# Kernel optimization log

Hardware: AMD Instinct MI355X
Metric: run time of the kernel (lower is better)

Reference implementation:

```python
import math
import jax
import jax.numpy as jnp
from jax import lax

D_MODEL = 1024
BATCH = 4
SEQ = 4096
DEPTH = 4

GRID_W = 64
CTX_LEN = 256
N_MOD = 9
MACARON = 0.5
ALPHA = (2 * DEPTH) ** 0.25
BETA = (8 * DEPTH) ** -0.25
LN_EPS = 1e-5
RMS_EPS = 1e-6
F_TINY = 1e-20
FFN_HIDDEN = 2816

HG_DK = 128
HG_DV = 128
HG_HEADS = (D_MODEL // 2) // HG_DV
HG_K = HG_HEADS * HG_DK
HG_V = HG_HEADS * HG_DV
HG_CHUNK = 64
POOL_WINDOWS = (2, 4, 8, 16)
POOL_GROUPS = 4
POOL_WIDTH = D_MODEL // 2
POOL_GC = POOL_WIDTH // POOL_GROUPS
EVEN_SIZES = (HG_K, HG_V, HG_V, HG_K, HG_K, POOL_WIDTH)
EVEN_IN = sum(EVEN_SIZES)
EVEN_SPLITS = tuple(sum(EVEN_SIZES[:i + 1]) for i in range(len(EVEN_SIZES) - 1))
EVEN_MIX = HG_V + POOL_WIDTH

DA_HD = 64
DA_VD = 2 * DA_HD
DA_HEADS = D_MODEL // DA_VD
DA_QK = DA_HEADS * 2 * DA_HD
ODD_IN = 2 * DA_QK + DA_HEADS * DA_VD
ODD_MIX = DA_HEADS * DA_VD
Q_BLOCK = 128
ROPE_BASE = 10000.0
ROPE_AXIS = DA_HD // 2

N_EVEN = (DEPTH + 1) // 2
N_ODD = DEPTH // 2


def layer_norm(x, g, b):
    xf = x.astype(jnp.float32)
    mu = jnp.mean(xf, axis=-1, keepdims=True)
    xc = xf - mu
    var = jnp.mean(xc * xc, axis=-1, keepdims=True)
    y = xc * lax.rsqrt(var + LN_EPS) * g.astype(jnp.float32) + b.astype(jnp.float32)
    return y.astype(x.dtype)


def rms_norm(x, w):
    xf = x.astype(jnp.float32)
    y = xf * lax.rsqrt(jnp.mean(xf * xf, axis=-1, keepdims=True) + RMS_EPS)
    return (y * w.astype(jnp.float32)).astype(x.dtype)


def modulate(x, shift, scale):
    return x * (1.0 + scale) + shift


def swiglu(h, w_in, w_out):
    a, b = jnp.split(h @ w_in, 2, axis=-1)
    return (jax.nn.silu(a) * b) @ w_out


def ffn_substep(x, mods, w_in, w_out, g, b):
    shift, scale, gate = mods
    y = swiglu(modulate(x, shift, scale), w_in, w_out)
    return layer_norm(ALPHA * x + MACARON * gate * y, g, b)


def to_heads(a, hd):
    bsz, n, _ = a.shape
    return a.reshape(bsz, n, -1, hd).transpose(0, 2, 1, 3)


def from_heads(a):
    bsz, nh, n, hd = a.shape
    return a.transpose(0, 2, 1, 3).reshape(bsz, n, nh * hd)


def gla_chunk_scan(q, k, v, log_f, s0):
    bsz, nh, t, _ = q.shape
    dv = v.shape[-1]
    n = t // HG_CHUNK

    def to_chunks(a):
        return jnp.moveaxis(a.reshape(bsz, nh, n, HG_CHUNK, a.shape[-1]), 2, 0)

    causal = jnp.tril(jnp.ones((HG_CHUNK, HG_CHUNK), dtype=bool))

    def step(s, inp):
        qi, ki, vi, gi = inp
        b = jnp.cumsum(gi.astype(jnp.float32), axis=-2)
        diff = b[..., :, None, :] - b[..., None, :, :]
        decay = jnp.where(causal[:, :, None], jnp.exp(jnp.minimum(diff, 0.0)), 0.0)
        scores = jnp.einsum('bhtd,bhsd,bhtsd->bhts', qi, ki, decay)
        o = (jnp.einsum('bhts,bhsv->bhtv', scores, vi)
             + jnp.einsum('bhtd,bhdv->bhtv', qi * jnp.exp(b), s))
        b_last = b[..., -1:, :]
        s_new = (jnp.exp(b_last[..., 0, :])[..., None] * s
                 + jnp.einsum('bhsd,bhsv->bhdv', ki * jnp.exp(b_last - b), vi))
        return s_new, o

    s_fin, o = lax.scan(step, s0, (to_chunks(q), to_chunks(k), to_chunks(v), to_chunks(log_f)))
    o = jnp.moveaxis(o, 0, 2).reshape(bsz, nh, t, dv)
    return o, s_fin


def hgrn2_gates(f_raw, lb):
    z = to_heads(f_raw, HG_DK).astype(jnp.float32)
    lbh = lb.reshape(HG_HEADS, 1, HG_DK)
    f = lbh + (1.0 - lbh) * jax.nn.sigmoid(z)
    log_f = jnp.log(jnp.maximum(f, F_TINY))
    return log_f, 1.0 - f


def hgrn2_bidir(q_c, i_c, f_c, q_l, i_l, f_l, lb):
    flip = lambda a: jnp.flip(a, axis=2)
    bsz = q_c.shape[0]
    zero = jnp.zeros((bsz, HG_HEADS, HG_DK, HG_DV), jnp.float32)
    lf, k = hgrn2_gates(f_c[0], lb[0])
    o_cf, s_cf = gla_chunk_scan(q_c, k, i_c, lf, zero)
    lf, k = hgrn2_gates(f_l[0], lb[0])
    o_lf, _ = gla_chunk_scan(q_l, k, i_l, lf, s_cf)
    lf, k = hgrn2_gates(f_c[1], lb[1])
    o_cb, s_cb = gla_chunk_scan(flip(q_c), flip(k), flip(i_c), flip(lf), zero)
    lf, k = hgrn2_gates(f_l[1], lb[1])
    o_lb, _ = gla_chunk_scan(flip(q_l), flip(k), flip(i_l), flip(lf), s_cb)
    return o_cf + flip(o_cb), o_lf + flip(o_lb)


def multiscale_pool(u, pool_w, pool_scale):
    bsz, n, _ = u.shape
    uf = u.astype(jnp.float32)
    csum = jnp.concatenate([jnp.zeros((bsz, 1, POOL_WIDTH), jnp.float32), jnp.cumsum(uf, axis=1)], axis=1)
    pos = jnp.arange(n)
    groups = []
    for gi, w in enumerate(POOL_WINDOWS):
        lo = jnp.clip(pos - w // 2, 0, n)
        hi = jnp.clip(pos + (w - w // 2), 0, n)
        sl = slice(gi * POOL_GC, (gi + 1) * POOL_GC)
        win_sum = csum[:, hi, sl] - csum[:, lo, sl]
        count = (hi - lo).astype(jnp.float32)[None, :, None]
        groups.append(win_sum / count - uf[:, :, sl])
    pooled = jnp.stack(groups, axis=2)
    y = jnp.einsum('bngc,gcd->bngd', pooled, pool_w.astype(jnp.float32)).reshape(bsz, n, POOL_WIDTH)
    return (y * pool_scale.astype(jnp.float32)).astype(u.dtype)


def hgrn2_pool_mixer(h_lat, h_ctx, w_in, w_out, lb, norm_w, pool_w, pool_scale, need_ctx):
    def split(h):
        q, i, g, f_fw, f_bw, u = jnp.split(h @ w_in, EVEN_SPLITS, axis=-1)
        return to_heads(q, HG_DK) * HG_DK ** -0.5, to_heads(i, HG_DV), g, (f_fw, f_bw), u

    q_l, i_l, g_l, f_l, u_l = split(h_lat)
    q_c, i_c, g_c, f_c, u_c = split(h_ctx)
    o_c, o_l = hgrn2_bidir(q_c, i_c, f_c, q_l, i_l, f_l, lb)

    def readout(o, g, u):
        rec = from_heads(rms_norm(o, norm_w)).astype(u.dtype) * jax.nn.silu(g)
        return jnp.concatenate([rec, multiscale_pool(u, pool_w, pool_scale)], axis=-1) @ w_out

    y_lat = readout(o_l, g_l, u_l)
    y_ctx = readout(o_c, g_c, u_c) if need_ctx else None
    return y_lat, y_ctx


def axial_rope_tables(t):
    rows = t // GRID_W
    row = jnp.repeat(jnp.arange(rows, dtype=jnp.float32), GRID_W)
    col = jnp.tile(jnp.arange(GRID_W, dtype=jnp.float32), rows)
    inv_freq = ROPE_BASE ** (-jnp.arange(0, ROPE_AXIS, 2, dtype=jnp.float32) / ROPE_AXIS)
    ang_r = row[:, None] * inv_freq
    ang_c = col[:, None] * inv_freq
    ang = jnp.concatenate([ang_r, ang_r, ang_c, ang_c], axis=-1)
    return jnp.cos(ang), jnp.sin(ang)


def rotate_half(a):
    a1, a2 = jnp.split(a, 2, axis=-1)
    return jnp.concatenate([-a2, a1], axis=-1)


def apply_axial_rope(a, cos, sin):
    a_r, a_c = jnp.split(a, 2, axis=-1)
    return a * cos + jnp.concatenate([rotate_half(a_r), rotate_half(a_c)], axis=-1) * sin


def lambda_init(layer):
    return 0.8 - 0.6 * math.exp(-0.3 * layer)


def diff_attention_mixer(h_lat, h_ctx, w_in, w_out, lam_vec, sub_w, lam_init, need_ctx):
    bsz, t, _ = h_lat.shape

    def project(h):
        n = h.shape[1]
        q, k, v = jnp.split(h @ w_in, (DA_QK, 2 * DA_QK), axis=-1)
        q = q.reshape(bsz, n, DA_HEADS, 2, DA_HD).transpose(0, 2, 3, 1, 4) * DA_HD ** -0.5
        k = k.reshape(bsz, n, DA_HEADS, 2, DA_HD).transpose(0, 2, 3, 1, 4)
        return q, k, to_heads(v, DA_VD)

    q_l, k_l, v_l = project(h_lat)
    q_c, k_c, v_c = project(h_ctx)
    cos, sin = axial_rope_tables(t)
    q_l = apply_axial_rope(q_l, cos, sin).astype(h_lat.dtype)
    k_l = apply_axial_rope(k_l, cos, sin).astype(h_lat.dtype)
    lv = lam_vec.astype(jnp.float32)
    lam = jnp.exp(jnp.sum(lv[0] * lv[1])) - jnp.exp(jnp.sum(lv[2] * lv[3])) + lam_init

    def diff_attend(q, k, v):
        s = jnp.einsum('bhmqd,bhmkd->bhmqk', q, k).astype(jnp.float32)
        p = jax.nn.softmax(s, axis=-1)
        w = p[:, :, 0] - lam * p[:, :, 1]
        return jnp.einsum('bhqk,bhkv->bhqv', w.astype(v.dtype), v)

    k_all = jnp.concatenate([k_c, k_l], axis=3)
    v_all = jnp.concatenate([v_c, v_l], axis=2)
    n_blk = t // Q_BLOCK
    q_blocks = jnp.moveaxis(q_l.reshape(bsz, DA_HEADS, 2, n_blk, Q_BLOCK, DA_HD), 3, 0)
    o_l = lax.map(lambda qb: diff_attend(qb, k_all, v_all), q_blocks)
    o_l = jnp.moveaxis(o_l, 0, 2).reshape(bsz, DA_HEADS, t, DA_VD)

    def readout(o):
        return from_heads(rms_norm(o, sub_w) * (1.0 - lam_init)) @ w_out

    y_lat = readout(o_l)
    y_ctx = readout(diff_attend(q_c, k_c, v_c)) if need_ctx else None
    return y_lat, y_ctx


def setup_inputs(seed: int = 0) -> dict:
    key = jax.random.key(seed)
    ks = jax.random.split(key, 20)
    D = D_MODEL

    def nrm(k, shape, s):
        return jax.random.normal(k, shape, jnp.float32) * s

    return {
        'x': nrm(ks[0], (BATCH, SEQ, D), 1.0),
        'c': nrm(ks[1], (BATCH, D), 1.0),
        'ctx': nrm(ks[2], (BATCH, CTX_LEN, D), 1.0),
        'c_ctx': nrm(ks[3], (D,), 1.0),
        'w_ada': nrm(ks[4], (DEPTH, D, N_MOD * D), 0.5 * D ** -0.5),
        'b_ada': nrm(ks[5], (DEPTH, N_MOD * D), 0.02),
        'ln_g': 1.0 + nrm(ks[6], (DEPTH, 3, D), 0.02),
        'ln_b': nrm(ks[7], (DEPTH, 3, D), 0.02),
        'w_ffn_in': nrm(ks[8], (DEPTH, 2, D, 2 * FFN_HIDDEN), D ** -0.5),
        'w_ffn_out': nrm(ks[9], (DEPTH, 2, FFN_HIDDEN, D), BETA * FFN_HIDDEN ** -0.5),
        'w_in_even': nrm(ks[10], (N_EVEN, D, EVEN_IN), D ** -0.5),
        'w_out_even': nrm(ks[11], (N_EVEN, EVEN_MIX, D), BETA * EVEN_MIX ** -0.5),
        'hg_lb': nrm(ks[12], (N_EVEN, 2, HG_K), 0.5),
        'hg_norm_w': 1.0 + nrm(ks[13], (N_EVEN, HG_DV), 0.02),
        'pool_w': nrm(ks[14], (N_EVEN, POOL_GROUPS, POOL_GC, POOL_GC), POOL_GC ** -0.5),
        'pool_scale': 1.0 + nrm(ks[15], (N_EVEN, POOL_WIDTH), 0.1),
        'w_in_odd': nrm(ks[16], (N_ODD, D, ODD_IN), D ** -0.5),
        'w_out_odd': nrm(ks[17], (N_ODD, ODD_MIX, D), BETA * ODD_MIX ** -0.5),
        'da_lambda': nrm(ks[18], (N_ODD, 4, DA_HD), 0.1),
        'da_sub_w': 1.0 + nrm(ks[19], (N_ODD, DA_VD), 0.02),
    }


def reference(x, c, ctx, c_ctx, w_ada, b_ada, ln_g, ln_b, w_ffn_in, w_ffn_out,
              w_in_even, w_out_even, hg_lb, hg_norm_w, pool_w, pool_scale,
              w_in_odd, w_out_odd, da_lambda, da_sub_w):
    lb_soft = jax.nn.softmax(hg_lb.astype(jnp.float32), axis=0)
    lb_all = jnp.cumsum(lb_soft, axis=0) - lb_soft[0]
    c_act = jax.nn.silu(c)
# ... rest of the reference not shown
```

## Files before the change

### kernel.hip

```cpp
#include <hip/hip_runtime.h>
#include <hip/hip_cooperative_groups.h>
#include <cstdio>
namespace cg = cooperative_groups;

typedef __attribute__((ext_vector_type(8))) short bf16x8;
typedef __attribute__((ext_vector_type(4))) float f32x4;
typedef unsigned short u16;

#ifndef MULTI_LAUNCH
#define MULTI_LAUNCH 0
#endif

constexpr int D = 1024, NB = 4, SEQ = 4096, CTX = 256, FH = 2816;
constexpr int ML = NB * SEQ, MC = NB * CTX, MT = ML + MC;
constexpr int TK = CTX + SEQ;
constexpr int NCH = TK / 64;
constexpr float ALPHA = 1.6817928305074290f;
constexpr float LOG2E = 1.4426950408889634f;

constexpr size_t al256(size_t x) { return (x + 255) & ~(size_t)255; }
constexpr size_t OFF_WFI = 0;
constexpr size_t OFF_WFO = OFF_WFI + al256((size_t)4 * 2 * 5632 * 1024 * 2);
constexpr size_t OFF_WMI = OFF_WFO + al256((size_t)4 * 2 * 1024 * 2816 * 2);
constexpr size_t OFF_WMO = OFF_WMI + al256((size_t)4 * 3072 * 1024 * 2);
// ... 81 lines not shown
    __syncthreads();
    char* cur = smem + (kt & 1) * 32768;
    if (kt + 1 < nk) {
      char* nxt = smem + ((kt + 1) & 1) * 32768;
#pragma unroll
      for (int i = 0; i < 4; ++i) {
        glds16(ga[i] + (kt + 1) * BK, nxt + (tid + i * 256) * 16);
        glds16(gb[i] + (kt + 1) * BK, nxt + 16384 + (tid + i * 256) * 16);
      }
    }
#pragma unroll
    for (int ks = 0; ks < 2; ++ks) {
      bf16x8 a[4], b[4];
#pragma unroll
      for (int m = 0; m < 4; ++m) a[m] = *(const bf16x8*)(cur + swz128(wr * 64 + m * 16 + fr, ks * 4 + fq));
#pragma unroll
      for (int n = 0; n < 4; ++n) b[n] = *(const bf16x8*)(cur + 16384 + swz128(wc * 64 + n * 16 + fr, ks * 4 + fq));
#pragma unroll
      for (int m = 0; m < 4; ++m)
#pragma unroll
        for (int n = 0; n < 4; ++n) acc[m][n] = mfma16(b[n], a[m], acc[m][n]);
    }
  }
  epi(acc, m0 + wr * 64, n0 + wc * 64, fr, fq);
}

template <class Epi>
__device__ __forceinline__ void gemm_phase(const u16* A, int lda, const u16* Bt, int M, int N, int K, char* smem,
                                           const Epi& epi) {
  const int nM = M / BM, nN = N / BN, ntile = nM * nN;
  constexpr int WGM = 16;
  for (int t = blockIdx.x; t < ntile; t += gridDim.x) {
    int nig = WGM * nN, gid = t / nig, fm = gid * WGM, gsz = min(nM - fm, WGM);
    int pm = fm + (t % nig) % gsz, pn = (t % nig) / gsz;
    gemm_tile(A, lda, Bt, K, K, pm * BM, pn * BN, smem, epi);
  }
}

struct EpiSwiglu {
  u16* hid;
  __device__ __forceinline__ void operator()(f32x4 (&acc)[4][4], int rb, int cb, int fr, int fq) const {
#pragma unroll
    for (int m = 0; m < 4; ++m)
#pragma unroll
      for (int n = 0; n < 4; n += 2) {
        int row = rb + m * 16 + fr, hc = (cb >> 1) + (n >> 1) * 16 + fq * 4;
        uint2 v = {pk2(silu(acc[m][n][0]) * acc[m][n + 1][0], silu(acc[m][n][1]) * acc[m][n + 1][1]),
                   pk2(silu(acc[m][n][2]) * acc[m][n + 1][2], silu(acc[m][n][3]) * acc[m][n + 1][3])};
        *(uint2*)(hid + (size_t)row * FH + hc) = v;
      }
  }
};
struct EpiF32 {
  float* y;
  __device__ __forceinline__ void operator()(f32x4 (&acc)[4][4], int rb, int cb, int fr, int fq) const {
#pragma unroll
    for (int m = 0; m < 4; ++m)
#pragma unroll
      for (int n = 0; n < 4; ++n)
        *(float4*)(y + (size_t)(rb + m * 16 + fr) * D + cb + n * 16 + fq * 4) =
            float4{acc[m][n][0], acc[m][n][1], acc[m][n][2], acc[m][n][3]};
  }
};
struct EpiPool {
  u16* mix; const float* scale; int g;
  __device__ __forceinline__ void operator()(f32x4 (&acc)[4][4], int rb, int cb, int fr, int fq) const {
#pragma unroll
    for (int n = 0; n < 4; ++n) {
      int col = g * 128 + cb + n * 16 + fq * 4;
      float4 sc = *(const float4*)(scale + col);
#pragma unroll
      for (int m = 0; m < 4; ++m) {
        uint2 v = {pk2(acc[m][n][0] * sc.x, acc[m][n][1] * sc.y), pk2(acc[m][n][2] * sc.z, acc[m][n][3] * sc.w)};
        *(uint2*)(mix + (size_t)(rb + m * 16 + fr) * D + 512 + col) = v;
      }
    }
  }
};
__device__ __forceinline__ void store_vt(u16* vt, int nh, f32x4 (&acc)[4][4], int rb, int fcol0, int fr, int fq) {
#pragma unroll
  for (int m = 0; m < 4; ++m) {
    int row = rb + m * 16 + fr, b, pos;
    row_bpos(row, b, pos);
#pragma unroll
    for (int n = 0; n < 4; ++n) {
      int fc = fcol0 + n * 16 + fq * 4, h = fc >> 7, f = fc & 127;
      u16* o = vt + ((size_t)((b * nh + h) * 128 + f)) * TK + pos;
#pragma unroll
      for (int j = 0; j < 4; ++j) o[(size_t)j * TK] = f2bf(acc[m][n][j]);
    }
  }
}
struct EpiProjEven {
  u16* proj; u16* vt;
  __device__ __forceinline__ void operator()(f32x4 (&acc)[4][4], int rb, int cb, int fr, int fq) const {
    if (cb >= 512 && cb < 1024) { store_vt(vt, 4, acc, rb, cb - 512, fr, fq); return; }
    const float sc = (cb < 512) ? 0.08838834764831845f : 1.f;
#pragma unroll
    for (int m = 0; m < 4; ++m)
#pragma unroll
      for (int n = 0; n < 4; ++n) {
        uint2 v = {pk2(acc[m][n][0] * sc, acc[m][n][1] * sc), pk2(acc[m][n][2] * sc, acc[m][n][3] * sc)};
        *(uint2*)(proj + (size_t)(rb + m * 16 + fr) * 3072 + cb + n * 16 + fq * 4) = v;
      }
  }
};
struct EpiProjOdd {
  u16* proj; u16* vt; const float* rope;
  __device__ __forceinline__ void operator()(f32x4 (&acc)[4][4], int rb, int cb, int fr, int fq) const {
    if (cb >= 2048) { store_vt(vt, 8, acc, rb, cb - 2048, fr, fq); return; }
    const float sc = (cb < 1024) ? 0.125f * LOG2E : 1.f;
#pragma unroll
    for (int m = 0; m < 4; ++m) {
      int row = rb + m * 16 + fr;
      f32x4 v0 = acc[m][0], v1 = acc[m][1], v2 = acc[m][2], v3 = acc[m][3];
      if (row < ML) {
        int t = row & 4095, pr = t >> 6, pc = t & 63;
        const float* rr = rope + (pr * 16 + fq * 4) * 2;
        const float* rc = rope + (pc * 16 + fq * 4) * 2;
        float4 r0 = *(const float4*)rr, r1 = *(const float4*)(rr + 4), c0 = *(const float4*)rc, c1 = *(const float4*)(rc + 4);
        float cs[4] = {r0.x, r0.z, r1.x, r1.z}, sn[4] = {r0.y, r0.w, r1.y, r1.w};
        float cs2[4] = {c0.x, c0.z, c1.x, c1.z}, sn2[4] = {c0.y, c0.w, c1.y, c1.w};
#pragma unroll
        for (int j = 0; j < 4; ++j) {
          float a0 = v0[j] * cs[j] - v1[j] * sn[j], a1 = v1[j] * cs[j] + v0[j] * sn[j];
          float a2 = v2[j] * cs2[j] - v3[j] * sn2[j], a3 = v3[j] * cs2[j] + v2[j] * sn2[j];
          v0[j] = a0; v1[j] = a1; v2[j] = a2; v3[j] = a3;
        }
      }
      u16* o = proj + (size_t)row * 3072 + cb + fq * 4;
      *(uint2*)(o) = uint2{pk2(v0[0] * sc, v0[1] * sc), pk2(v0[2] * sc, v0[3] * sc)};
      *(uint2*)(o + 16) = uint2{pk2(v1[0] * sc, v1[1] * sc), pk2(v1[2] * sc, v1[3] * sc)};
      *(uint2*)(o + 32) = uint2{pk2(v2[0] * sc, v2[1] * sc), pk2(v2[2] * sc, v2[3] * sc)};
      *(uint2*)(o + 48) = uint2{pk2(v3[0] * sc, v3[1] * sc), pk2(v3[2] * sc, v3[3] * sc)};
    }
  }
};

__device__ __forceinline__ void convert_tile(const float* __restrict__ src, int K, int N, u16* __restrict__ dst, int tile,
                                             bool swiglu, char* smem) {
  float* t = (float*)smem;
  const int tid = get_tid();
  const int nN = N / 64, nt = tile % nN, kt = tile / nN, k0 = kt * 64, n0 = nt * 64;
  __syncthreads();
#pragma unroll
  for (int i = 0; i < 16; ++i) {
    int k = (tid >> 6) + 4 * i, n = tid & 63;
    t[k * 65 + n] = src[(size_t)(k0 + k) * N + n0 + n];
  }
  __syncthreads();
#pragma unroll
  for (int i = 0; i < 8; ++i) {
    int n = (tid >> 5) + 8 * i, k2 = (tid & 31) * 2;
    int c = n0 + n, nr = c;
    if (swiglu) nr = (c < FH) ? (32 * (c >> 4) + (c & 15)) : (32 * ((c - FH) >> 4) + 16 + ((c - FH) & 15));
    *(unsigned*)(dst + (size_t)nr * K + k0 + k2) = pk2(t[k2 * 65 + n], t[(k2 + 1) * 65 + n]);
  }
}

__device__ void phase_prep(const P& p, char* smem) {
  const int tid = get_tid();
  constexpr int N_ADA = 576, N_TR = 4 * 5248 + 32;
  for (int item = blockIdx.x; item < N_ADA + N_TR + 1; item += gridDim.x) {
    if (item < N_ADA) {
      float* act = (float*)smem;
      float* red = (float*)(smem + 20480);
      const int l = item / 144, cb = (item % 144) * 64;
      __syncthreads();
      for (int i = tid; i < 5120; i += 256) {
        int r = i >> 10, k = i & 1023;
        float v = r < 4 ? p.c[r * 1024 + k] : p.c_ctx[k];
        act[i] = silu(v);
      }
      __syncthreads();
      const int tx = tid & 63, kg = tid >> 6;
      float a0 = 0, a1 = 0, a2 = 0, a3 = 0, a4 = 0;
      const float* w = p.w_ada + ((size_t)l * 1024 + kg * 256) * 9216 + cb + tx;
#pragma unroll 8
      for (int k = 0; k < 256; ++k) {
        float wv = w[(size_t)k * 9216];
        int kk = kg * 256 + k;
        a0 += act[kk] * wv; a1 += act[1024 + kk] * wv; a2 += act[2048 + kk] * wv; a3 += act[3072 + kk] * wv;
        a4 += act[4096 + kk] * wv;
      }
      red[(kg * 5 + 0) * 64 + tx] = a0; red[(kg * 5 + 1) * 64 + tx] = a1; red[(kg * 5 + 2) * 64 + tx] = a2;
      red[(kg * 5 + 3) * 64 + tx] = a3; red[(kg * 5 + 4) * 64 + tx] = a4;
      __syncthreads();
      for (int i = tid; i < 320; i += 256) {
        int r = i >> 6, x = i & 63;
        float s = red[(0 * 5 + r) * 64 + x] + red[(1 * 5 + r) * 64 + x] + red[(2 * 5 + r) * 64 + x] + red[(3 * 5 + r) * 64 + x];
        ((float*)(p.ws + OFF_MODS))[(size_t)(l * 5 + r) * 9216 + cb + x] = s + p.b_ada[l * 9216 + cb + x];
      }
    } else if (item < N_ADA + N_TR) {
      int idx = item - N_ADA;
      if (idx < 4 * 5248) {
        int l = idx / 5248, r = idx % 5248;
        if (r < 2816) {
          int f = r / 1408, tile = r % 1408;
          convert_tile(p.w_ffn_in + (size_t)(l * 2 + f) * 1024 * 5632, 1024, 5632,
                       (u16*)(p.ws + OFF_WFI) + (size_t)(l * 2 + f) * 5632 * 1024, tile, true, smem);
        } else if (r < 4224) {
          int f = (r - 2816) / 704, tile = (r - 2816) % 704;
          convert_tile(p.w_ffn_out + (size_t)(l * 2 + f) * 2816 * 1024, 2816, 1024,
                       (u16*)(p.ws + OFF_WFO) + (size_t)(l * 2 + f) * 1024 * 2816, tile, false, smem);
        } else if (r < 4992) {
          const float* src = (l & 1) ? p.w_in_odd + (size_t)(l >> 1) * 1024 * 3072 : p.w_in_even + (size_t)(l >> 1) * 1024 * 3072;
          convert_tile(src, 1024, 3072, (u16*)(p.ws + OFF_WMI) + (size_t)l * 3072 * 1024, r - 4224, false, smem);
        } else {
          const float* src = (l & 1) ? p.w_out_odd + (size_t)(l >> 1) * 1024 * 1024 : p.w_out_even + (size_t)(l >> 1) * 1024 * 1024;
          convert_tile(src, 1024, 1024, (u16*)(p.ws + OFF_WMO) + (size_t)l * 1024 * 1024, r - 4992, false, smem);
        }
      } else {
        int i2 = idx - 4 * 5248, eg = i2 >> 2, tile = i2 & 3;
        convert_tile(p.pool_w + (size_t)eg * 128 * 128, 128, 128, (u16*)(p.ws + OFF_WPL) + (size_t)eg * 128 * 128, tile, false, smem);
      }
    } else {
      float* LB = (float*)(p.ws + OFF_LB);
      for (int i = tid; i < 1024; i += 256) {
        float a0 = p.hg_lb[i], a1 = p.hg_lb[1024 + i];
        float mx = fmaxf(a0, a1), e0 = __expf(a0 - mx), e1 = __expf(a1 - mx);
        LB[i] = 0.f;
        LB[1024 + i] = e1 / (e0 + e1);
      }
      if (tid < 2) {
        const float* lv = p.da_lambda + tid * 256;
        float s0 = 0, s1 = 0;
        for (int i = 0; i < 64; ++i) { s0 += lv[i] * lv[64 + i]; s1 += lv[128 + i] * lv[192 + i]; }
        float li = 0.8f - 0.6f * expf(-0.3f * (float)(2 * tid + 1));
        ((float*)(p.ws + OFF_LAM))[tid] = expf(s0) - expf(s1) + li;
      }
      float* rope = (float*)(p.ws + OFF_ROPE);
      for (int i = tid; i < 1024; i += 256) {
        int pos = i >> 4, fi = i & 15;
        float inv = exp2f(-(float)fi * (13.287712379549449f / 16.f));
        float ang = (float)pos * inv;
        float k = rintf(ang * 0.15915494309189535f);
        float r = fmaf(-k, 6.28125f, ang);
        r = fmaf(-k, 1.9353071795864769e-3f, r);
        rope[i * 2] = cosf(r);
        rope[i * 2 + 1] = sinf(r);
      }
    }
  }
}

__device__ void phase_rows(const P& p, int mode, int l, int sub, int M, bool final_out) {
  const int tid = get_tid(), lane = tid & 63, wid = tid >> 6;
  float* X = (float*)(p.ws + OFF_X);
  const float* Y = (const float*)(p.ws + OFF_Y);
  u16* H = (u16*)(p.ws + OFF_H);
  const float* MODS = (const float*)(p.ws + OFF_MODS);
  int nl, si;
  if (mode == 0) { nl = 0; si = 0; }
  else if (sub == 0) { nl = l; si = 3; }
  else if (sub == 1) { nl = l; si = 6; }
  else { nl = l + 1; si = 0; }
  const float gs = (sub == 1) ? 1.f : 0.5f;
  for (int row = blockIdx.x * 4 + wid; row < M; row += gridDim.x * 4) {
    const int mr = mod_row(row);
    float v[16];
    if (mode == 0) {
      const float* src = row < ML ? p.x + (size_t)row * D : p.ctx + (size_t)(row - ML) * D;
#pragma unroll
      for (int i = 0; i < 4; ++i) {
        float4 t = *(const float4*)(src + i * 256 + lane * 4);
        v[i * 4] = t.x; v[i * 4 + 1] = t.y; v[i * 4 + 2] = t.z; v[i * 4 + 3] = t.w;
      }
    } else {
      const float* gate = MODS + (size_t)(l * 5 + mr) * 9216 + (2 + 3 * sub) * 1024;
      float s = 0.f;
#pragma unroll
      for (int i = 0; i < 4; ++i) {
        int c = i * 256 + lane * 4;
        float4 xv = *(const float4*)(X + (size_t)row * D + c), yv = *(const float4*)(Y + (size_t)row * D + c);
        float4 gv = *(const float4*)(gate + c);
        v[i * 4] = ALPHA * xv.x + gs * gv.x * yv.x; v[i * 4 + 1] = ALPHA * xv.y + gs * gv.y * yv.y;
        v[i * 4 + 2] = ALPHA * xv.z + gs * gv.z * yv.z; v[i * 4 + 3] = ALPHA * xv.w + gs * gv.w * yv.w;
        s += v[i * 4] + v[i * 4 + 1] + v[i * 4 + 2] + v[i * 4 + 3];
      }
#pragma unroll
      for (int o = 1; o < 64; o <<= 1) s = xor_sum(s, o);
      const float mu = s * (1.f / 1024.f);
      float q = 0.f;
#pragma unroll
      for (int i = 0; i < 16; ++i) { v[i] -= mu; q += v[i] * v[i]; }
#pragma unroll
      for (int o = 1; o < 64; o <<= 1) q = xor_sum(q, o);
      const float rstd = rsqrtf(q * (1.f / 1024.f) + 1e-5f);
      const float* lg = p.ln_g + (size_t)(l * 3 + sub) * D;
      const float* lbp = p.ln_b + (size_t)(l * 3 + sub) * D;
#pragma unroll
      for (int i = 0; i < 4; ++i) {
        int c = i * 256 + lane * 4;
        float4 g4 = *(const float4*)(lg + c), b4 = *(const float4*)(lbp + c);
        v[i * 4] = v[i * 4] * rstd * g4.x + b4.x; v[i * 4 + 1] = v[i * 4 + 1] * rstd * g4.y + b4.y;
        v[i * 4 + 2] = v[i * 4 + 2] * rstd * g4.z + b4.z; v[i * 4 + 3] = v[i * 4 + 3] * rstd * g4.w + b4.w;
      }
    }
    if (final_out) {
#pragma unroll
      for (int i = 0; i < 4; ++i)
        *(float4*)(p.out + (size_t)row * D + i * 256 + lane * 4) = float4{v[i * 4], v[i * 4 + 1], v[i * 4 + 2], v[i * 4 + 3]};
      continue;
    }
    const float* sh = MODS + (size_t)(nl * 5 + mr) * 9216 + si * 1024;
#pragma unroll
    for (int i = 0; i < 4; ++i) {
      int c = i * 256 + lane * 4;
      *(float4*)(X + (size_t)row * D + c) = float4{v[i * 4], v[i * 4 + 1], v[i * 4 + 2], v[i * 4 + 3]};
      float4 s4 = *(const float4*)(sh + c), c4 = *(const float4*)(sh + 1024 + c);
      uint2 hv = {pk2(v[i * 4] * (1.f + c4.x) + s4.x, v[i * 4 + 1] * (1.f + c4.y) + s4.y),
                  pk2(v[i * 4 + 2] * (1.f + c4.z) + s4.z, v[i * 4 + 3] * (1.f + c4.w) + s4.w)};
      *(uint2*)(H + (size_t)row * D + c) = hv;
    }
  }
}

__device__ void phase_attn(const P& p, int l, char* smem) {
  const int tid = get_tid(), lane = tid & 63, w = tid >> 6, fr = lane & 15, fq = lane >> 4;
  const u16* PROJ = (const u16*)(p.ws + OFF_PROJ);
  const u16* VT = (const u16*)(p.ws + OFF_VT);
  u16* MIX = (u16*)(p.ws + OFF_MIX);
  const float lam = ((const float*)(p.ws + OFF_LAM))[l >> 1];
  const float lam_init = 0.8f - 0.6f * expf(-0.3f * (float)l);
  const float* subw = p.da_sub_w + (l >> 1) * 128;
  const int n_items = (l == 3) ? 2048 : 2176;
  for (int item = blockIdx.x; item < n_items; item += gridDim.x) {
    int b, h, qrow0, nkt;
    if (item < 2048) { b = item >> 9; h = (item >> 6) & 7; qrow0 = b * 4096 + (item & 63) * 64; nkt = 68; }
    else { int it = item - 2048; b = it >> 5; h = (it >> 2) & 7; qrow0 = ML + b * 256 + (it & 3) * 64; nkt = 4; }
    bf16x8 qf[2][2];
    {
      const u16* qp = PROJ + (size_t)(qrow0 + w * 16 + fr) * 3072 + h * 128 + fq * 8;
#pragma unroll
      for (int m = 0; m < 2; ++m)
#pragma unroll
        for (int ks = 0; ks < 2; ++ks) qf[m][ks] = *(const bf16x8*)(qp + m * 64 + ks * 32);
    }
    f32x4 O[2][8];
#pragma unroll
    for (int m = 0; m < 2; ++m)
#pragma unroll
      for (int v = 0; v < 8; ++v) O[m][v] = f32x4{0.f, 0.f, 0.f, 0.f};
    float mrun[2] = {-1e30f, -1e30f}, lsum[2] = {0.f, 0.f};
    const u16* vbase = VT + (size_t)((b * 8 + h) * 128) * TK;
    auto stage = [&](int kt, char* buf) {
      const int krow0 = kt < 4 ? ML + b * 256 + kt * 64 : b * 4096 + (kt - 4) * 64;
#pragma unroll
      for (int i = 0; i < 4; ++i) {
        int q = tid + i * 256;
        int key = q >> 4, ch = (q & 15) ^ (key & 15);
        glds16(PROJ + (size_t)(krow0 + key) * 3072 + 1024 + h * 128 + ch * 8, buf + q * 16);
        int dv = q >> 3, c2 = (q & 7) ^ ((dv >> 1) & 7);
        glds16(vbase + (size_t)dv * TK + kt * 64 + c2 * 8, buf + 16384 + q * 16);
      }
    };
    __syncthreads();
    stage(0, smem);
    for (int kt = 0; kt < nkt; ++kt) {
      __syncthreads();
      char* cur = smem + (kt & 1) * 32768;
      if (kt + 1 < nkt) stage(kt + 1, smem + ((kt + 1) & 1) * 32768);
      bf16x8 pb[2][2];
#pragma unroll
      for (int m = 0; m < 2; ++m) {
        f32x4 s[4];
// ... 115 lines not shown
#pragma unroll
    for (int n = 0; n < 4; ++n) acc[m][n] = f32x4{0.f, 0.f, 0.f, 0.f};
  const u16* vb = IT + (size_t)((b * 4 + h) * 128) * TK + pos0;
#pragma unroll
  for (int ks = 0; ks < 2; ++ks) {
    bf16x8 a[4], bb[4];
#pragma unroll
    for (int m = 0; m < 4; ++m) a[m] = *(const bf16x8*)(vb + (size_t)(wr * 64 + m * 16 + fr) * TK + ks * 32 + fq * 8);
#pragma unroll
    for (int n = 0; n < 4; ++n) bb[n] = *(const bf16x8*)(smem + swz128(wc * 64 + n * 16 + fr, ks * 4 + fq));
#pragma unroll
    for (int m = 0; m < 4; ++m)
#pragma unroll
      for (int n = 0; n < 4; ++n) acc[m][n] = mfma16(a[m], bb[n], acc[m][n]);
  }
  float* up = U + (size_t)(seq * NCH + c) * 16384;
#pragma unroll
  for (int m = 0; m < 4; ++m)
#pragma unroll
    for (int n = 0; n < 4; ++n)
#pragma unroll
      for (int j = 0; j < 4; ++j) up[(wr * 64 + m * 16 + fq * 4 + j) * 128 + wc * 64 + n * 16 + fr] = acc[m][n][j];
}

__device__ void pool_item(const P& p, int item) {
  const int tid = get_tid();
  const u16* PROJ = (const u16*)(p.ws + OFF_PROJ);
  u16* PO = (u16*)(p.ws + OFF_POOLED);
  const int ch = tid * 2, g = ch >> 7, w = 2 << g;
  for (int i = 0; i < 32; ++i) {
    const int row = item * 32 + i;
    int base, n, pos;
    if (row < ML) { base = row & ~4095; n = 4096; pos = row & 4095; }
    else { base = ML + ((row - ML) & ~255); n = 256; pos = (row - ML) & 255; }
    const int lo = max(pos - w / 2, 0), hi = min(pos + w - w / 2, n);
    float s0 = 0.f, s1 = 0.f;
    for (int r = lo; r < hi; ++r) {
      unsigned v = *(const unsigned*)(PROJ + (size_t)(base + r) * 3072 + 2560 + ch);
      s0 += bf2f((u16)(v & 0xffff)); s1 += bf2f((u16)(v >> 16));
    }
    unsigned v = *(const unsigned*)(PROJ + (size_t)row * 3072 + 2560 + ch);
    const float ic = 1.f / (float)(hi - lo);
    *(unsigned*)(PO + (size_t)row * 512 + ch) = pk2(s0 * ic - bf2f((u16)(v & 0xffff)), s1 * ic - bf2f((u16)(v >> 16)));
  }
}

__device__ void hg_scan_item(const P& p, int item) {
  float* U = (float*)(p.ws + OFF_U);
  const float* DEC = (const float*)(p.ws + OFF_DEC);
  const int ei = item * 256 + get_tid(), seq = ei >> 14, vd = ei & 16383, d = vd & 127;
  float* up = U + (size_t)seq * NCH * 16384 + vd;
  const float* dp = DEC + (size_t)seq * NCH * 128 + d;
  float s = 0.f;
  for (int c = 0; c < NCH; c += 4) {
    float u0 = up[(size_t)c * 16384], u1 = up[(size_t)(c + 1) * 16384], u2 = up[(size_t)(c + 2) * 16384], u3 = up[(size_t)(c + 3) * 16384];
    float d0 = dp[c * 128], d1 = dp[(c + 1) * 128], d2 = dp[(c + 2) * 128], d3 = dp[(c + 3) * 128];
    up[(size_t)c * 16384] = s; s = d0 * s + u0;
    up[(size_t)(c + 1) * 16384] = s; s = d1 * s + u1;
    up[(size_t)(c + 2) * 16384] = s; s = d2 * s + u2;
    up[(size_t)(c + 3) * 16384] = s; s = d3 * s + u3;
  }
}

__device__ void hg_o_item(const P& p, int e, int item, char* smem) {
  const int tid = get_tid(), lane = tid & 63, w = tid >> 6, fr = lane & 15, fq = lane >> 4;
  const u16* PROJ = (const u16*)(p.ws + OFF_PROJ);
  const u16* IT = (const u16*)(p.ws + OFF_VT);
  const float* S = (const float*)(p.ws + OFF_U);
  const float* LB = (const float*)(p.ws + OFF_LB);
  u16* MIX = (u16*)(p.ws + OFF_MIX);
  const int tc = item % NCH, bh = item / NCH, h = bh & 3, b = bh >> 2;
  int row0, pos0;
  chunk_rows(b, tc, row0, pos0);
  char* qh = smem;
  char* kh = smem + 16384;
  char* vt = smem + 32768;
  float* eref = (float*)(smem + 49152);
  __syncthreads();
  {
    const u16* vb = IT + (size_t)((b * 4 + h) * 128) * TK + pos0;
#pragma unroll
    for (int i = 0; i < 4; ++i) {
      int q = tid + i * 256, dv = q >> 3, c2 = (q & 7) ^ ((dv >> 1) & 7);
      glds16(vb + (size_t)dv * TK + c2 * 8, vt + q * 16);
    }
  }
  f32x4 O[8];
#pragma unroll
  for (int v = 0; v < 8; ++v) O[v] = f32x4{0.f, 0.f, 0.f, 0.f};
  const int d = tid & 127, half = tid >> 7;
  for (int dir = 0; dir < 2; ++dir) {
    const int c = dir ? (tc < 4 ? 3 - tc : 4 + 63 - (tc - 4)) : tc;
    const int seq = (b * 4 + h) * 2 + dir;
    const float lb = LB[(e * 2 + dir) * 512 + h * 128 + d];
    const u16* zp = PROJ + (size_t)row0 * 3072 + 1536 + dir * 512 + h * 128 + d;
    const u16* qp = PROJ + (size_t)row0 * 3072 + h * 128 + d;
    if (dir) __syncthreads();
    float rel = 0.f;
    if (!half) {
#pragma unroll 8
      for (int tau = 31; tau >= 0; --tau) {
        int t = dir ? 63 - tau : tau;
        float f = lb + (1.f - lb) * sigm(bf2f(zp[(size_t)t * 3072]));
        float lf = __logf(fmaxf(f, 1e-20f));
        float q = bf2f(qp[(size_t)t * 3072]);
        int off = swz256(t, d >> 3) + (d & 7) * 2;
        *(u16*)(qh + off) = f2bf(q * __expf(rel));
        *(u16*)(kh + off) = f2bf((1.f - f) * __expf(-rel));
        rel -= lf;
      }
      eref[d] = __expf(-rel);
    } else {
#pragma unroll 8
// ... 103 lines not shown
    if ((++_sp & 255u) == 0u) { if (xb_ld(&(bar)[XB_TMO])) break; if (_sp > XB_SPIN_CAP) { atomicAdd(&(bar)[XB_TMO], 1u); break; } } } } while (0)
struct GB { unsigned* bar; unsigned x, nloc, nx; };
__device__ __forceinline__ void gb_complete(unsigned* bar, unsigned x, unsigned& nloc, unsigned& nx) {
  const unsigned G = gridDim.x;
  unsigned sum, cnt, mine, sp = 0u;
  for (;;) {
    sum = 0u; cnt = 0u; mine = 0u;
#pragma unroll
    for (unsigned j = 0; j < 16; ++j) { const unsigned c = xb_ld(&bar[XB_XCNT(j)]); sum += c; cnt += (c > 0u) ? 1u : 0u; mine = (j == x) ? c : mine; }
    if (sum == G) break;
    __builtin_amdgcn_s_sleep(1);
    if ((++sp & 255u) == 0u) { if (xb_ld(&bar[XB_TMO])) break; if (sp > XB_SPIN_CAP) { atomicAdd(&bar[XB_TMO], 1u); break; } }
  }
  nloc = mine > 0u ? mine : 1u; nx = cnt > 0u ? cnt : 1u;
}
__device__ __forceinline__ void gbar(GB& b) {
  asm volatile("s_waitcnt vmcnt(0)" ::: "memory");
  __syncthreads();
  if (threadIdx.x == 0) {
    unsigned* bar = b.bar;
    __builtin_amdgcn_s_waitcnt(0);
    if (b.nloc == 0u) gb_complete(bar, b.x, b.nloc, b.nx);
    const unsigned nloc = b.nloc, nx = b.nx;
    const unsigned old = xb_add(&bar[XB_XSUB(b.x)], 1u);
    const unsigned gen = old / nloc;
    if (old + 1u == (gen + 1u) * nloc) {
      __builtin_amdgcn_fence(__ATOMIC_RELEASE, "agent");
      asm volatile("s_waitcnt vmcnt(0)" ::: "memory");
      const unsigned og = xb_add(&bar[XB_TOP], 1u);
      const unsigned tg = og / nx;
      if (og + 1u == (tg + 1u) * nx) xb_add(&bar[XB_TOPGEN], 1u);
      else XB_SPIN(xb_ld(&bar[XB_TOPGEN]) == tg, bar);
      __builtin_amdgcn_fence(__ATOMIC_ACQUIRE, "agent");
      xb_add(&bar[XB_XGEN(b.x)], 1u);
      asm volatile("s_waitcnt vmcnt(0)" ::: "memory");
    } else {
      XB_SPIN(xb_ld(&bar[XB_XGEN(b.x)]) == gen, bar);
      __builtin_amdgcn_fence(__ATOMIC_ACQUIRE, "agent");
      asm volatile("s_waitcnt vmcnt(0)" ::: "memory");
    }
  }
  __syncthreads();
}

constexpr int PH_PER_EVEN = 12, PH_PER_ODD = 10;
constexpr int N_PHASES = 2 + 2 * PH_PER_EVEN + 2 * PH_PER_ODD;

__device__ __forceinline__ void run_phase(const P& pin, int ph, char* smem) {
  P p = pin;
  asm volatile("" : "+s"(p.ws));
  asm volatile("" : "+s"(p.out));
  u16* H = (u16*)(p.ws + OFF_H);
  u16* HID = (u16*)(p.ws + OFF_HID);
  float* Y = (float*)(p.ws + OFF_Y);
  u16* PROJ = (u16*)(p.ws + OFF_PROJ);
  u16* VT = (u16*)(p.ws + OFF_VT);
  u16* MIX = (u16*)(p.ws + OFF_MIX);
  if (ph == 0) { phase_prep(p, smem); return; }
  if (ph == 1) { phase_rows(p, 0, 0, 0, MT, false); return; }
  int q = ph - 2, l;
  if (q < PH_PER_EVEN) l = 0;
  else if (q < PH_PER_EVEN + PH_PER_ODD) { l = 1; q -= PH_PER_EVEN; }
  else if (q < 2 * PH_PER_EVEN + PH_PER_ODD) { l = 2; q -= PH_PER_EVEN + PH_PER_ODD; }
  else { l = 3; q -= 2 * PH_PER_EVEN + PH_PER_ODD; }
  const bool even = !(l & 1), last = (l == 3);
  int step = q;
  if (!even && q >= 5) step = q + 2;
  const int Mpost = last ? ML : MT;
  const u16* WFI = (const u16*)(p.ws + OFF_WFI);
  const u16* WFO = (const u16*)(p.ws + OFF_WFO);
  switch (step) {
    case 0: gemm_phase(H, D, WFI + (size_t)(l * 2 + 0) * 5632 * 1024, MT, 5632, 1024, smem, EpiSwiglu{HID}); break;
    case 1: gemm_phase(HID, FH, WFO + (size_t)(l * 2 + 0) * 1024 * 2816, MT, 1024, 2816, smem, EpiF32{Y}); break;
    case 2: phase_rows(p, 1, l, 0, MT, false); break;
    case 3:
      if (even) gemm_phase(H, D, (const u16*)(p.ws + OFF_WMI) + (size_t)l * 3072 * 1024, MT, 3072, 1024, smem, EpiProjEven{PROJ, VT});
      else gemm_phase(H, D, (const u16*)(p.ws + OFF_WMI) + (size_t)l * 3072 * 1024, MT, 3072, 1024, smem,
                      EpiProjOdd{PROJ, VT, (const float*)(p.ws + OFF_ROPE)});
      break;
    case 4:
      if (even) {
        for (int it = blockIdx.x; it < 32 * NCH + MT / 32; it += gridDim.x) {
          if (it < 32 * NCH) hg_u_item(p, l >> 1, it, smem);
          else pool_item(p, it - 32 * NCH);
        }
      } else phase_attn(p, l, smem);
      break;
    case 5: {
      for (int it = blockIdx.x; it < 2048 + 4 * (MT / 128); it += gridDim.x) {
        if (it < 2048) hg_scan_item(p, it);
        else {
          int t = it - 2048, g = t / (MT / 128), mt = t % (MT / 128);
          gemm_tile((const u16*)(p.ws + OFF_POOLED) + g * 128, 512,
                    (const u16*)(p.ws + OFF_WPL) + (size_t)((l >> 1) * 4 + g) * 128 * 128, 128, 128, mt * 128, 0, smem,
                    EpiPool{MIX, p.pool_scale + (l >> 1) * 512, g});
        }
      }
    } break;
    case 6:
      for (int it = blockIdx.x; it < 16 * NCH; it += gridDim.x) hg_o_item(p, l >> 1, it, smem);
      break;
    case 7: gemm_phase(MIX, D, (const u16*)(p.ws + OFF_WMO) + (size_t)l * 1024 * 1024, Mpost, 1024, 1024, smem, EpiF32{Y}); break;
    case 8: phase_rows(p, 1, l, 1, Mpost, false); break;
    case 9: gemm_phase(H, D, WFI + (size_t)(l * 2 + 1) * 5632 * 1024, Mpost, 5632, 1024, smem, EpiSwiglu{HID}); break;
    case 10: gemm_phase(HID, FH, WFO + (size_t)(l * 2 + 1) * 1024 * 2816, Mpost, 1024, 2816, smem, EpiF32{Y}); break;
    case 11: phase_rows(p, 1, l, 2, Mpost, last); break;
  }
// ... 57 lines not shown
```

Baseline: 8.063 ms.

## Store GEMM output Y as bf16, vectorize conversions, two-row layernorm, deeper scan batching

The f32 GEMM epilogue now writes bf16 into Y, and the residual/layernorm row phase reads it back as bf16, halving that intermediate's traffic. The row phase handles two rows per wavefront to raise memory-level parallelism. The weight-convert tile uses float4 loads and 16-byte stores, and the HGRN chunk scan loads 17 chunks at a time, relying on NCH being a multiple of 17 (68). Holding Y in bf16 loses precision in the residual path.

```diff
diff --git a/kernel.hip b/kernel.hip
--- a/kernel.hip
+++ b/kernel.hip
@@ -157,14 +157,14 @@
   }
 };
 struct EpiF32 {
-  float* y;
+  u16* y;
   __device__ __forceinline__ void operator()(f32x4 (&acc)[4][4], int rb, int cb, int fr, int fq) const {
 #pragma unroll
     for (int m = 0; m < 4; ++m)
 #pragma unroll
       for (int n = 0; n < 4; ++n)
-        *(float4*)(y + (size_t)(rb + m * 16 + fr) * D + cb + n * 16 + fq * 4) =
-            float4{acc[m][n][0], acc[m][n][1], acc[m][n][2], acc[m][n][3]};
+        *(uint2*)(y + (size_t)(rb + m * 16 + fr) * D + cb + n * 16 + fq * 4) =
+            uint2{pk2(acc[m][n][0], acc[m][n][1]), pk2(acc[m][n][2], acc[m][n][3])};
   }
 };
 struct EpiPool {
@@ -249,17 +249,20 @@
   const int nN = N / 64, nt = tile % nN, kt = tile / nN, k0 = kt * 64, n0 = nt * 64;
   __syncthreads();
 #pragma unroll
-  for (int i = 0; i < 16; ++i) {
-    int k = (tid >> 6) + 4 * i, n = tid & 63;
-    t[k * 65 + n] = src[(size_t)(k0 + k) * N + n0 + n];
+  for (int i = 0; i < 4; ++i) {
+    int k = (tid >> 4) + 16 * i, n4 = (tid & 15) * 4;
+    float4 v = *(const float4*)(src + (size_t)(k0 + k) * N + n0 + n4);
+    t[k * 65 + n4] = v.x; t[k * 65 + n4 + 1] = v.y; t[k * 65 + n4 + 2] = v.z; t[k * 65 + n4 + 3] = v.w;
   }
   __syncthreads();
 #pragma unroll
-  for (int i = 0; i < 8; ++i) {
-    int n = (tid >> 5) + 8 * i, k2 = (tid & 31) * 2;
+  for (int i = 0; i < 2; ++i) {
+    int q = tid + i * 256, n = q >> 3, kc = (q & 7) * 8;
     int c = n0 + n, nr = c;
     if (swiglu) nr = (c < FH) ? (32 * (c >> 4) + (c & 15)) : (32 * ((c - FH) >> 4) + 16 + ((c - FH) & 15));
-    *(unsigned*)(dst + (size_t)nr * K + k0 + k2) = pk2(t[k2 * 65 + n], t[(k2 + 1) * 65 + n]);
+    uint4 o = {pk2(t[kc * 65 + n], t[(kc + 1) * 65 + n]), pk2(t[(kc + 2) * 65 + n], t[(kc + 3) * 65 + n]),
+               pk2(t[(kc + 4) * 65 + n], t[(kc + 5) * 65 + n]), pk2(t[(kc + 6) * 65 + n], t[(kc + 7) * 65 + n])};
+    *(uint4*)(dst + (size_t)nr * K + k0 + kc) = o;
   }
 }
 
@@ -352,7 +355,7 @@
 __device__ void phase_rows(const P& p, int mode, int l, int sub, int M, bool final_out) {
   const int tid = get_tid(), lane = tid & 63, wid = tid >> 6;
   float* X = (float*)(p.ws + OFF_X);
-  const float* Y = (const float*)(p.ws + OFF_Y);
+  const u16* Y = (const u16*)(p.ws + OFF_Y);
   u16* H = (u16*)(p.ws + OFF_H);
   const float* MODS = (const float*)(p.ws + OFF_MODS);
   int nl, si;
@@ -361,62 +364,90 @@
   else if (sub == 1) { nl = l; si = 6; }
   else { nl = l + 1; si = 0; }
   const float gs = (sub == 1) ? 1.f : 0.5f;
-  for (int row = blockIdx.x * 4 + wid; row < M; row += gridDim.x * 4) {
-    const int mr = mod_row(row);
-    float v[16];
+  const float* lg = p.ln_g + (size_t)(l * 3 + sub) * D;
+  const float* lbp = p.ln_b + (size_t)(l * 3 + sub) * D;
+  for (int row0 = (blockIdx.x * 4 + wid) * 2; row0 < M; row0 += gridDim.x * 8) {
+    const int mr = mod_row(row0);
+    float v[2][16];
     if (mode == 0) {
-      const float* src = row < ML ? p.x + (size_t)row * D : p.ctx + (size_t)(row - ML) * D;
-#pragma unroll
-      for (int i = 0; i < 4; ++i) {
-        float4 t = *(const float4*)(src + i * 256 + lane * 4);
-        v[i * 4] = t.x; v[i * 4 + 1] = t.y; v[i * 4 + 2] = t.z; v[i * 4 + 3] = t.w;
+#pragma unroll
+      for (int r = 0; r < 2; ++r) {
+        const int row = row0 + r;
+        const float* src = row < ML ? p.x + (size_t)row * D : p.ctx + (size_t)(row - ML) * D;
+#pragma unroll
+        for (int i = 0; i < 4; ++i) {
+          float4 t = *(const float4*)(src + i * 256 + lane * 4);
+          v[r][i * 4] = t.x; v[r][i * 4 + 1] = t.y; v[r][i * 4 + 2] = t.z; v[r][i * 4 + 3] = t.w;
+        }
       }
     } else {
       const float* gate = MODS + (size_t)(l * 5 + mr) * 9216 + (2 + 3 * sub) * 1024;
-      float s = 0.f;
-#pragma unroll
-      for (int i = 0; i < 4; ++i) {
-        int c = i * 256 + lane * 4;
-        float4 xv = *(const float4*)(X + (size_t)row * D + c), yv = *(const float4*)(Y + (size_t)row * D + c);
-        float4 gv = *(const float4*)(gate + c);
-        v[i * 4] = ALPHA * xv.x + gs * gv.x * yv.x; v[i * 4 + 1] = ALPHA * xv.y + gs * gv.y * yv.y;
-        v[i * 4 + 2] = ALPHA * xv.z + gs * gv.z * yv.z; v[i * 4 + 3] = ALPHA * xv.w + gs * gv.w * yv.w;
-        s += v[i * 4] + v[i * 4 + 1] + v[i * 4 + 2] + v[i * 4 + 3];
-      }
-#pragma unroll
-      for (int o = 1; o < 64; o <<= 1) s = xor_sum(s, o);
-      const float mu = s * (1.f / 1024.f);
-      float q = 0.f;
-#pragma unroll
-      for (int i = 0; i < 16; ++i) { v[i] -= mu; q += v[i] * v[i]; }
-#pragma unroll
-      for (int o = 1; o < 64; o <<= 1) q = xor_sum(q, o);
-      const float rstd = rsqrtf(q * (1.f / 1024.f) + 1e-5f);
-      const float* lg = p.ln_g + (size_t)(l * 3 + sub) * D;
-      const float* lbp = p.ln_b + (size_t)(l * 3 + sub) * D;
+      float4 xv[2][4]; uint2 yv[2][4]; float4 gv[4];
+#pragma unroll
+      for (int r = 0; r < 2; ++r)
+#pragma unroll
+        for (int i = 0; i < 4; ++i) {
+          int c = i * 256 + lane * 4;
+          xv[r][i] = *(const float4*)(X + (size_t)(row0 + r) * D + c);
+          yv[r][i] = *(const uint2*)(Y + (size_t)(row0 + r) * D + c);
+        }
+#pragma unroll
+      for (int i = 0; i < 4; ++i) gv[i] = *(const float4*)(gate + i * 256 + lane * 4);
+      float s[2] = {0.f, 0.f};
+#pragma unroll
+      for (int r = 0; r < 2; ++r)
+#pragma unroll
+        for (int i = 0; i < 4; ++i) {
+          float y0 = bf2f((u16)(yv[r][i].x & 0xffff)), y1 = bf2f((u16)(yv[r][i].x >> 16));
+          float y2 = bf2f((u16)(yv[r][i].y & 0xffff)), y3 = bf2f((u16)(yv[r][i].y >> 16));
+          v[r][i * 4] = ALPHA * xv[r][i].x + gs * gv[i].x * y0; v[r][i * 4 + 1] = ALPHA * xv[r][i].y + gs * gv[i].y * y1;
+          v[r][i * 4 + 2] = ALPHA * xv[r][i].z + gs * gv[i].z * y2; v[r][i * 4 + 3] = ALPHA * xv[r][i].w + gs * gv[i].w * y3;
+          s[r] += v[r][i * 4] + v[r][i * 4 + 1] + v[r][i * 4 + 2] + v[r][i * 4 + 3];
+        }
+#pragma unroll
+      for (int o = 1; o < 64; o <<= 1) { s[0] = xor_sum(s[0], o); s[1] = xor_sum(s[1], o); }
+      float q[2] = {0.f, 0.f};
+#pragma unroll
+      for (int r = 0; r < 2; ++r) {
+        const float mu = s[r] * (1.f / 1024.f);
+#pragma unroll
+        for (int i = 0; i < 16; ++i) { v[r][i] -= mu; q[r] += v[r][i] * v[r][i]; }
+      }
+#pragma unroll
+      for (int o = 1; o < 64; o <<= 1) { q[0] = xor_sum(q[0], o); q[1] = xor_sum(q[1], o); }
 #pragma unroll
       for (int i = 0; i < 4; ++i) {
         int c = i * 256 + lane * 4;
         float4 g4 = *(const float4*)(lg + c), b4 = *(const float4*)(lbp + c);
-        v[i * 4] = v[i * 4] * rstd * g4.x + b4.x; v[i * 4 + 1] = v[i * 4 + 1] * rstd * g4.y + b4.y;
-        v[i * 4 + 2] = v[i * 4 + 2] * rstd * g4.z + b4.z; v[i * 4 + 3] = v[i * 4 + 3] * rstd * g4.w + b4.w;
+#pragma unroll
+        for (int r = 0; r < 2; ++r) {
+          const float rstd = rsqrtf(q[r] * (1.f / 1024.f) + 1e-5f);
+          v[r][i * 4] = v[r][i * 4] * rstd * g4.x + b4.x; v[r][i * 4 + 1] = v[r][i * 4 + 1] * rstd * g4.y + b4.y;
+          v[r][i * 4 + 2] = v[r][i * 4 + 2] * rstd * g4.z + b4.z; v[r][i * 4 + 3] = v[r][i * 4 + 3] * rstd * g4.w + b4.w;
+        }
       }
     }
     if (final_out) {
 #pragma unroll
-      for (int i = 0; i < 4; ++i)
-        *(float4*)(p.out + (size_t)row * D + i * 256 + lane * 4) = float4{v[i * 4], v[i * 4 + 1], v[i * 4 + 2], v[i * 4 + 3]};
+      for (int r = 0; r < 2; ++r)
+#pragma unroll
+        for (int i = 0; i < 4; ++i)
+          *(float4*)(p.out + (size_t)(row0 + r) * D + i * 256 + lane * 4) =
+              float4{v[r][i * 4], v[r][i * 4 + 1], v[r][i * 4 + 2], v[r][i * 4 + 3]};
       continue;
     }
     const float* sh = MODS + (size_t)(nl * 5 + mr) * 9216 + si * 1024;
 #pragma unroll
     for (int i = 0; i < 4; ++i) {
       int c = i * 256 + lane * 4;
-      *(float4*)(X + (size_t)row * D + c) = float4{v[i * 4], v[i * 4 + 1], v[i * 4 + 2], v[i * 4 + 3]};
       float4 s4 = *(const float4*)(sh + c), c4 = *(const float4*)(sh + 1024 + c);
-      uint2 hv = {pk2(v[i * 4] * (1.f + c4.x) + s4.x, v[i * 4 + 1] * (1.f + c4.y) + s4.y),
-                  pk2(v[i * 4 + 2] * (1.f + c4.z) + s4.z, v[i * 4 + 3] * (1.f + c4.w) + s4.w)};
-      *(uint2*)(H + (size_t)row * D + c) = hv;
+#pragma unroll
+      for (int r = 0; r < 2; ++r) {
+        *(float4*)(X + (size_t)(row0 + r) * D + c) = float4{v[r][i * 4], v[r][i * 4 + 1], v[r][i * 4 + 2], v[r][i * 4 + 3]};
+        uint2 hv = {pk2(v[r][i * 4] * (1.f + c4.x) + s4.x, v[r][i * 4 + 1] * (1.f + c4.y) + s4.y),
+                    pk2(v[r][i * 4 + 2] * (1.f + c4.z) + s4.z, v[r][i * 4 + 3] * (1.f + c4.w) + s4.w)};
+        *(uint2*)(H + (size_t)(row0 + r) * D + c) = hv;
+      }
     }
   }
 }
@@ -638,13 +669,12 @@
   float* up = U + (size_t)seq * NCH * 16384 + vd;
   const float* dp = DEC + (size_t)seq * NCH * 128 + d;
   float s = 0.f;
-  for (int c = 0; c < NCH; c += 4) {
-    float u0 = up[(size_t)c * 16384], u1 = up[(size_t)(c + 1) * 16384], u2 = up[(size_t)(c + 2) * 16384], u3 = up[(size_t)(c + 3) * 16384];
-    float d0 = dp[c * 128], d1 = dp[(c + 1) * 128], d2 = dp[(c + 2) * 128], d3 = dp[(c + 3) * 128];
-    up[(size_t)c * 16384] = s; s = d0 * s + u0;
-    up[(size_t)(c + 1) * 16384] = s; s = d1 * s + u1;
-    up[(size_t)(c + 2) * 16384] = s; s = d2 * s + u2;
-    up[(size_t)(c + 3) * 16384] = s; s = d3 * s + u3;
+  for (int c0 = 0; c0 < NCH; c0 += 17) {
+    float u[17], dd[17];
+#pragma unroll
+    for (int i = 0; i < 17; ++i) { u[i] = up[(size_t)(c0 + i) * 16384]; dd[i] = dp[(c0 + i) * 128]; }
+#pragma unroll
+    for (int i = 0; i < 17; ++i) { up[(size_t)(c0 + i) * 16384] = s; s = dd[i] * s + u[i]; }
   }
 }
 
@@ -854,7 +884,7 @@
   asm volatile("" : "+s"(p.out));
   u16* H = (u16*)(p.ws + OFF_H);
   u16* HID = (u16*)(p.ws + OFF_HID);
-  float* Y = (float*)(p.ws + OFF_Y);
+  u16* Y = (u16*)(p.ws + OFF_Y);
   u16* PROJ = (u16*)(p.ws + OFF_PROJ);
   u16* VT = (u16*)(p.ws + OFF_VT);
   u16* MIX = (u16*)(p.ws + OFF_MIX);
```

Result: faster. 7.737 ms (-4.0%).
